# Kernel optimization log

Hardware: AMD Instinct MI355X
Metric: run time of the kernel (lower is better)

The kernel has to match this reference:

```python
import math
import jax
import jax.numpy as jnp
from jax import lax
import numpy as np

D_MODEL = 1024
BATCH = 32
SEQ = 256
DEPTH = 2
DEC_BATCH = 4
DEC_SEQ = 4096
PAST_LEN = 256

GRID_W = 64
D_MIX = D_MODEL
SSM_WIDTH = D_MIX // 4
SSM_CH_PER_GROUP = 16
SSM_GROUPS = SSM_WIDTH // SSM_CH_PER_GROUP
SSM_STATE = 64
NA_WIDTH = D_MIX // 2
NA_HEAD_DIM = 64
NA_HEADS = NA_WIDTH // NA_HEAD_DIM
NA_MAX_ROWS = 8
NA_COLS = 16
GM_WIDTH = D_MIX - SSM_WIDTH - NA_WIDTH
GM_GROUPS = 4
GM_CHUNK = 128
D_FF = 2816
N_MOD = 9
IN_COLS = SSM_WIDTH + 3 * NA_WIDTH + 2 * GM_WIDTH
IN_SPLITS = (SSM_WIDTH, SSM_WIDTH + NA_WIDTH, SSM_WIDTH + 2 * NA_WIDTH, SSM_WIDTH + 3 * NA_WIDTH)
ATTN_Q_BLOCK = 128
RMS_EPS = 1e-6
LN_EPS = 1e-5
NEG_INF = -1e30


def rmsnorm(x, g):
    x32 = x.astype(jnp.float32)
    y = x32 * lax.rsqrt(jnp.mean(x32 * x32, axis=-1, keepdims=True) + RMS_EPS)
    return (y * g.astype(jnp.float32)).astype(x.dtype)


def layernorm(x):
    x32 = x.astype(jnp.float32)
    xc = x32 - jnp.mean(x32, axis=-1, keepdims=True)
    var = jnp.mean(xc * xc, axis=-1, keepdims=True)
    return (xc * lax.rsqrt(var + LN_EPS)).astype(x.dtype)


def modulate(h, shift, scale):
    return h * (1.0 + scale) + shift


def swiglu_ffn(h, w_in, w_out):
    gate, up = jnp.split(h @ w_in, 2, axis=-1)
    return (jax.nn.silu(gate) * up) @ w_out


def adaln(cond, w_ada, b_ada):
    mod = jax.nn.silu(cond) @ w_ada + b_ada
    return mod.reshape(cond.shape[0], N_MOD, D_MODEL)


def _linear_recurrence(e1, e2):
    a1, b1 = e1
    a2, b2 = e2
    return a1 * a2, a2 * b1 + b2


def ssm_mixer(x_ssm, lp, init_state):
    f32 = jnp.float32
    b_, seq_len, _ = x_ssm.shape
    u = x_ssm.astype(f32).reshape(b_, seq_len, SSM_GROUPS, SSM_CH_PER_GROUP)
    uc = u.astype(jnp.complex64)
    y = lp['ssm_d'].astype(f32).reshape(SSM_GROUPS, SSM_CH_PER_GROUP) * u
    finals = []
    for d in range(2):
        reverse = d == 1
        lam = lax.complex(lp['ssm_lambda_re'][d].astype(f32), lp['ssm_lambda_im'][d].astype(f32))
        dt = jnp.exp(lp['ssm_log_dt'][d].astype(f32))[:, None]
        lbar = jnp.exp(lam * dt)
        b_mat = lax.complex(lp['ssm_b_re'][d].astype(f32), lp['ssm_b_im'][d].astype(f32))
        bbar = ((lbar - 1.0) / lam)[..., None] * b_mat
        c_mat = lax.complex(lp['ssm_c_re'][d].astype(f32), lp['ssm_c_im'][d].astype(f32))
        bu = jnp.einsum('gpc,blgc->blgp', bbar, uc)
        if init_state is not None:
            s0 = lax.complex(init_state[:, d, ..., 0].astype(f32), init_state[:, d, ..., 1].astype(f32))
            edge = seq_len - 1 if reverse else 0
            bu = bu.at[:, edge].add(lbar * s0)
        a = jnp.broadcast_to(lbar, bu.shape)
        _, s = lax.associative_scan(_linear_recurrence, (a, bu), axis=1, reverse=reverse)
        y = y + jnp.real(jnp.einsum('gcp,blgp->blgc', c_mat, s))
        if init_state is None:
            fin = s[:, 0] if reverse else s[:, seq_len - 1]
            finals.append(jnp.stack([jnp.real(fin), jnp.imag(fin)], axis=-1))
    y = jax.nn.gelu(y.reshape(b_, seq_len, SSM_WIDTH))
    y = y * jax.nn.sigmoid(y @ lp['ssm_glu_w'].astype(f32) + lp['ssm_glu_b'].astype(f32))
    final_state = jnp.stack(finals, axis=1) if init_state is None else None
    return y.astype(x_ssm.dtype), final_state


def dense_attention(q, k, v):
    b_, s_len, h_, dh = q.shape
    nb = s_len // ATTN_Q_BLOCK
    qb = jnp.moveaxis(q.reshape(b_, nb, ATTN_Q_BLOCK, h_, dh), 1, 0)
    scale = dh ** -0.5

    def block(qi):
        s = jnp.einsum('bqhd,bkhd->bhqk', qi, k).astype(jnp.float32) * scale
        p = jax.nn.softmax(s, axis=-1).astype(v.dtype)
        return jnp.einsum('bhqk,bkhd->bqhd', p, v)

    out = lax.map(block, qb)
    return jnp.moveaxis(out, 0, 1).reshape(b_, s_len, h_ * dh)


def neighbourhood_attention(q, k, v, k_ctx, v_ctx, rpb):
    b_, seq_len, h_, dh = q.shape
    rows = seq_len // GRID_W
    kh = min(NA_MAX_ROWS, rows)
    kw = NA_COLS
    kb = 2 * kw
    nb = GRID_W // kw
    qcol = np.arange(GRID_W).reshape(nb, kw)
    kc0 = np.clip(np.arange(nb) * kw - kw // 2, 0, GRID_W - kb)
    kcol = kc0[:, None] + np.arange(kb)[None, :]
    cs = np.clip(qcol - kw // 2, 0, GRID_W - kw)
    win = (kcol[:, None, :] >= cs[:, :, None]) & (kcol[:, None, :] < cs[:, :, None] + kw)
    dc = np.clip(kcol[:, None, :] - qcol[:, :, None], -(kw - 1), kw - 1) + (kw - 1)
    bias_c = rpb[:, :, dc]
    q_g = q.reshape(b_, rows, GRID_W, h_, dh)
    k_g = k.reshape(b_, rows, GRID_W, h_, dh)
    v_g = v.reshape(b_, rows, GRID_W, h_, dh)
    scale = dh ** -0.5

    def row_block(r):
        rs = jnp.clip(r - kh // 2, 0, rows - kh)
        k_blk = lax.dynamic_slice_in_dim(k_g, rs, kh, axis=1)[:, :, kcol]
        v_blk = lax.dynamic_slice_in_dim(v_g, rs, kh, axis=1)[:, :, kcol]
        q_r = lax.dynamic_index_in_dim(q_g, r, axis=1, keepdims=False).reshape(b_, nb, kw, h_, dh)
        s_win = jnp.einsum('bnqhd,bknchd->bhnqkc', q_r, k_blk).astype(jnp.float32) * scale
        dr = rs + jnp.arange(kh) - r + (NA_MAX_ROWS - 1)
        bias = jnp.transpose(jnp.take(bias_c, dr, axis=1), (0, 2, 3, 1, 4))
        s_win = jnp.where(win[None, None, :, :, None, :], s_win + bias[None].astype(jnp.float32), NEG_INF)
        s_ctx = jnp.einsum('bnqhd,bkhd->bhnqk', q_r, k_ctx).astype(jnp.float32) * scale
        logits = jnp.concatenate([s_win.reshape(b_, h_, nb, kw, kh * kb), s_ctx], axis=-1)
        p = jax.nn.softmax(logits, axis=-1).astype(v.dtype)
        p_win = p[..., :kh * kb].reshape(b_, h_, nb, kw, kh, kb)
        p_ctx = p[..., kh * kb:]
        o = jnp.einsum('bhnqkc,bknchd->bnqhd', p_win, v_blk) + jnp.einsum('bhnqk,bkhd->bnqhd', p_ctx, v_ctx)
        return o.reshape(b_, GRID_W, h_, dh)

    out = lax.map(row_block, jnp.arange(rows))
    return jnp.moveaxis(out, 0, 1).reshape(b_, seq_len, h_ * dh)


def spatial_gating(uv, ws, bs):
    b_, seq_len, _ = uv.shape
    u, v = jnp.split(jax.nn.gelu(uv), 2, axis=-1)
    v = layernorm(v)
    vc = v.reshape(b_, seq_len // GM_CHUNK, GM_CHUNK, GM_GROUPS, GM_WIDTH // GM_GROUPS)
    sp = jnp.einsum('gij,bnjgc->bnigc', ws, vc) + jnp.transpose(bs)[:, :, None]
    return u * sp.reshape(b_, seq_len, GM_WIDTH)


def token_mixing(h, lp, ctx_kv, ssm_init):
    b_, seq_len, _ = h.shape
    x_ssm, q, k, v, uv = jnp.split(h @ lp['w_in'], IN_SPLITS, axis=-1)
    y_ssm, ssm_final = ssm_mixer(x_ssm, lp, ssm_init)
    q = rmsnorm(q.reshape(b_, seq_len, NA_HEADS, NA_HEAD_DIM), lp['na_q_norm'])
    k = rmsnorm(k.reshape(b_, seq_len, NA_HEADS, NA_HEAD_DIM), lp['na_k_norm'])
    v = v.reshape(b_, seq_len, NA_HEADS, NA_HEAD_DIM)
    if ctx_kv is None:
        y_na = dense_attention(q, k, v)
    else:
        y_na = neighbourhood_attention(q, k, v, ctx_kv[0], ctx_kv[1], lp['na_rpb'])
    y_gm = spatial_gating(uv, lp['gm_ws'], lp['gm_bs'])
    out = jnp.concatenate([y_ssm, y_na, y_gm], axis=-1) @ lp['w_out']
    ctx_state = (k, v, ssm_final) if ctx_kv is None else None
    return out, ctx_state


def trunk_layer(x, mod, lp, ctx_kv, ssm_init):
    mod = mod.astype(x.dtype)
    sh1, sc1, g1, sh2, sc2, g2, sh3, sc3, g3 = [mod[:, i][:, None, :] for i in range(N_MOD)]
    h = modulate(rmsnorm(x, lp['norm_ffn1']), sh1, sc1)
    x = x + 0.5 * g1 * swiglu_ffn(h, lp['ffn1_w_in'], lp['ffn1_w_out'])
    h = modulate(rmsnorm(x, lp['norm_mix']), sh2, sc2)
    mix, ctx_state = token_mixing(h, lp, ctx_kv, ssm_init)
    x = x + g2 * mix
    h = modulate(rmsnorm(x, lp['norm_ffn2']), sh3, sc3)
    x = x + 0.5 * g3 * swiglu_ffn(h, lp['ffn2_w_in'], lp['ffn2_w_out'])
    return x, ctx_state


def setup_inputs(seed: int = 0) -> dict:
    key = jax.random.key(seed)
    ks = jax.random.split(key, 40)
    f32 = jnp.float32

    def nrm(k, shape, scale):
        return jax.random.normal(k, shape, f32) * scale

    def gain(k, shape):
        return 1.0 + 0.01 * jax.random.normal(k, shape, f32)

    ssm_shape = (DEPTH, 2, SSM_GROUPS, SSM_STATE)
    n_idx = jnp.arange(SSM_STATE, dtype=f32)
    return {
        'x_prompt': nrm(ks[0], (BATCH, SEQ, D_MODEL), 1.0),
        'x_sample': nrm(ks[1], (DEC_BATCH, DEC_SEQ, D_MODEL), 1.0),
        'c': nrm(ks[2], (DEC_BATCH, D_MODEL), 1.0),
        'cache_k': nrm(ks[3], (DEC_BATCH, DEPTH, PAST_LEN, NA_HEADS, NA_HEAD_DIM), 1.0),
        'cache_v': nrm(ks[4], (DEC_BATCH, DEPTH, PAST_LEN, NA_HEADS, NA_HEAD_DIM), 1.0),
        'state_ssm': nrm(ks[5], (DEC_BATCH, DEPTH, 2, SSM_GROUPS, SSM_STATE, 2), 0.1),
        'c_ctx': nrm(ks[6], (D_MODEL,), 1.0),
        'w_ada': nrm(ks[7], (DEPTH, D_MODEL, N_MOD * D_MODEL), 0.02),
        'b_ada': nrm(ks[8], (DEPTH, N_MOD * D_MODEL), 0.02),
        'norm_ffn1': gain(ks[9], (DEPTH, D_MODEL)),
        'ffn1_w_in': nrm(ks[10], (DEPTH, D_MODEL, 2 * D_FF), D_MODEL ** -0.5),
        'ffn1_w_out': nrm(ks[11], (DEPTH, D_FF, D_MODEL), D_FF ** -0.5),
        'norm_mix': gain(ks[12], (DEPTH, D_MODEL)),
        'w_in': nrm(ks[13], (DEPTH, D_MODEL, IN_COLS), D_MODEL ** -0.5),
        'w_out': nrm(ks[14], (DEPTH, D_MIX, D_MODEL), D_MIX ** -0.5),
        'ssm_lambda_re': -0.5 + nrm(ks[15], ssm_shape, 0.01),
        'ssm_lambda_im': math.pi * n_idx + nrm(ks[16], ssm_shape, 0.01),
        'ssm_log_dt': jax.random.uniform(ks[17], (DEPTH, 2, SSM_GROUPS), f32, math.log(1e-3), math.log(1e-1)),
        'ssm_b_re': nrm(ks[18], (DEPTH, 2, SSM_GROUPS, SSM_STATE, SSM_CH_PER_GROUP), (2 * SSM_CH_PER_GROUP) ** -0.5),
        'ssm_b_im': nrm(ks[19], (DEPTH, 2, SSM_GROUPS, SSM_STATE, SSM_CH_PER_GROUP), (2 * SSM_CH_PER_GROUP) ** -0.5),
        'ssm_c_re': nrm(ks[20], (DEPTH, 2, SSM_GROUPS, SSM_CH_PER_GROUP, SSM_STATE), (2 * SSM_STATE) ** -0.5),
        'ssm_c_im': nrm(ks[21], (DEPTH, 2, SSM_GROUPS, SSM_CH_PER_GROUP, SSM_STATE), (2 * SSM_STATE) ** -0.5),
        'ssm_d': nrm(ks[22], (DEPTH, SSM_WIDTH), 1.0),
        'ssm_glu_w': nrm(ks[23], (DEPTH, SSM_WIDTH, SSM_WIDTH), SSM_WIDTH ** -0.5),
# ... rest of the reference not shown
```

## Files before the change

kernel.hip:

```cpp
#include <hip/hip_runtime.h>
#include <hip/hip_cooperative_groups.h>
#include <cstdio>
#include <cstdint>

typedef unsigned short bf16_t;
namespace {
constexpr int D = 1024, BATCH = 32, SEQ = 256, DEPTH = 2, DB = 4, DSEQ = 4096, PAST = 256;
constexpr int GW = 64, SSMW = 256, NAW = 512, NH = 8, HD = 64, GMW = 256, FF = 2816, NMOD = 9, INC = 2304;
constexpr int SG = 16, SC = 16, SP = 64;
constexpr int MC = BATCH * SEQ, ML = DB * DSEQ, MT = MC + ML;
constexpr size_t MiB = 1u << 20;
constexpr size_t WS_CTL = 0, WS_MOD = 1 * MiB, WS_SSMP = 2 * MiB, WS_CK = 3 * MiB, WS_CVT = 5 * MiB, WS_E = 7 * MiB;
constexpr size_t WS_WSB = 13 * MiB, WS_GLT = 13 * MiB + MiB / 2;
constexpr size_t WS_BMF = 14 * MiB, WS_CFF = 14 * MiB + MiB / 2;
constexpr size_t WS_SHW = MiB + 384 * 1024, WS_ROWSS = 15 * MiB, WS_WN = 15 * MiB + 768 * 1024;
constexpr int SHW_LAYER = 5 * (2 * 2 * FF + INC), SHW_J1 = 5 * 2 * FF, SHW_J2 = 5 * (2 * FF + INC);
constexpr size_t WS_W = 16 * MiB, WS_H = 96 * MiB, WS_ACT = 144 * MiB;
constexpr size_t WS_XSSM = 144 * MiB, WS_Q = 168 * MiB, WS_K = 192 * MiB, WS_VT = 216 * MiB, WS_U = 240 * MiB, WS_VG = 252 * MiB;
constexpr size_t WS_SIN = 264 * MiB, WS_MIX = 276 * MiB, WS_XH2B = 324 * MiB, WS_END = 332 * MiB;
constexpr size_t XH_OUT_OFF = 48 * MiB; constexpr int XH2_SPLIT_PM = 80;
constexpr size_t O_YP = 0, O_YS = (size_t)MC * D, O_CK = (size_t)MT * D, O_CV = O_CK + (size_t)BATCH * DEPTH * SEQ * NAW,
                 O_ST = O_CV + (size_t)BATCH * DEPTH * SEQ * NAW;

__device__ __forceinline__ float bf2f(bf16_t v) { return __uint_as_float(((unsigned)v) << 16); }
__device__ __forceinline__ bf16_t f2bf(float f) { unsigned u = __float_as_uint(f); return (bf16_t)((u + 0x7fffu + ((u >> 16) & 1u)) >> 16); }
__device__ __forceinline__ float silu_f(float x) { return x / (1.f + __expf(-x)); }
__device__ __forceinline__ float gelu_tanh(float x) { const float u = 0.7978845608028654f * (x + 0.044715f * x * x * x); return 0.5f * x * (1.f + tanhf(u)); }
__device__ __forceinline__ int modrow(int m) { return m < MC ? 0 : 1 + (m - MC) / DSEQ; }
__device__ __forceinline__ float wave_sum(float v) {
#pragma unroll
    for (int o = 1; o < 64; o <<= 1) v += __shfl_xor(v, o);
    return v;
}

struct Params {
    const float* in[33];
    float* out;
    unsigned char* ws;
    int ph_lo, ph_hi, rep_mask, pad;
};


template <int OFF> __device__ __forceinline__ unsigned long long karg64() {
    unsigned long long v;
    asm volatile("s_load_dwordx2 %0, %1, %2\n\ts_waitcnt lgkmcnt(0)" : "=s"(v) : "s"(__builtin_amdgcn_kernarg_segment_ptr()), "i"(OFF) : "memory");
    return v;
}
__device__ __forceinline__ int tid_opaque() { int t = threadIdx.x; asm volatile("" : "+v"(t)); return t; }
#define GASP __attribute__((address_space(1)))
#define PIN(i) ((const float*)(const GASP float*)karg64<8 * (i)>())
#define POUT ((float*)(GASP float*)karg64<8 * 33>())
#define PWS ((unsigned char*)(GASP unsigned char*)karg64<8 * 34>())
constexpr int NWAVES = 8, LDS_BYTES = 147456, LDS_CTL_OFF = LDS_BYTES - 64, CW_BAR = 4096;
constexpr size_t WL_STRIDE = 40 * MiB, WO_W1A = 0, WO_W2A = 11 * MiB, WO_WIN = 16 * MiB + MiB / 2, WO_WOUT = 21 * MiB, WO_W1B = 23 * MiB, WO_W2B = 34 * MiB;
enum { PH_PRO = 0, PH_X0 = 1, PH_F1IN = 2, PH_F1OUT, PH_WIN, PH_MIX1, PH_MIXC, PH_MIX2, PH_WOUT, PH_F2IN, PH_F2OUT, PH_PER_LAYER = 9 };
constexpr int NPHASES = 2 + DEPTH * PH_PER_LAYER;
constexpr int PROBE_REP_MASK = 0;


namespace pg8 {
#define PG8_LAS __attribute__((address_space(3)))
typedef unsigned short bf16_t;
typedef short bf16x8 __attribute__((ext_vector_type(8)));
typedef float f32x4 __attribute__((ext_vector_type(4)));
typedef unsigned u32x4 __attribute__((ext_vector_type(4)));
constexpr int BM = 256, BK = 64, HALF = 128, HTB = HALF * BK * 2  , STAGE_BYTES = 8 * HTB, NXCD = 8, WGM = 8;

__host__ __device__ __forceinline__ int lds_byte(int r, int c) { const int st = (r >> 4) * 2 + (c >> 5), rr = r & 15, cc = c & 31, ob = rr * 64 + cc * 2; return st * 1024 + (ob ^ (((ob >> 9) & 1) << 5)); }
__host__ __device__ __forceinline__ void stage_rc(int b, int& R, int& C) { const int st = b / 1024, sb = b % 1024, swz = sb ^ (((sb >> 9) & 1) << 5); R = (st >> 1) * 16 + swz / 64; C = (st & 1) * 32 + (swz % 64) / 2; }
__host__ __device__ __forceinline__ int perm32(int rho) { const int n = rho >> 4, i = rho & 15; return 8 * (i >> 2) + 4 * n + (i & 3); }

struct Unit { int pm, pn, mask; };
struct Gemm { const bf16_t* A; const bf16_t* Bt; int M, N, K; };

struct StaticOrder {
    int nM, nN, nwg, G, c;
    __host__ __device__ void init(int M, int N, int G_, int c_) { nM = M / BM; nN = N / BM; nwg = nM * nN; G = G_; c = c_; }
    __host__ __device__ bool next(int i, Unit& u) const {
        const int rfull = nwg / G, left = nwg - rfull * G;
        long L = (long)i * G + c; u.mask = 3;
        if (i == rfull && left > 0 && 2 * left <= G) { if (c >= 2 * left) return false; L = (long)i * G + (c >> 1); u.mask = 1 << (c & 1); }
        if (L >= nwg) return false;
        int wgid = (int)L; { const int q = nwg / NXCD, r = nwg % NXCD, xcd = wgid % NXCD, off = wgid / NXCD; wgid = (xcd < r ? xcd * (q + 1) : r * (q + 1) + (xcd - r) * q) + off; }
        const int nig = WGM * nN, gid = wgid / nig, fm = gid * WGM, gsz = (nM - fm) < WGM ? (nM - fm) : WGM;
        u.pm = fm + ((wgid % nig) % gsz); u.pn = (wgid % nig) / gsz; return true;
    }
    __device__ __forceinline__ void a_ready(const Unit&) const {}
    __device__ __forceinline__ void done(const Unit&) const {}
};
__device__ __forceinline__ unsigned cvt_pk_bf16(float lo, float hi) { unsigned r; asm volatile("v_cvt_pk_bf16_f32 %0, %1, %2" : "=v"(r) : "v"(lo), "v"(hi)); return r; }

__device__ __forceinline__ float silu_fast(float x) { return x * __builtin_amdgcn_rcpf(1.f + __builtin_amdgcn_exp2f(-1.4426950408889634f * x)); }
__device__ __forceinline__ float gelu_fast(float x) {
    const float u2 = 1.5957691216057308f * (x + 0.044715f * x * x * x);
    return x * __builtin_amdgcn_rcpf(1.f + __builtin_amdgcn_exp2f(-1.4426950408889634f * u2));
}
struct EpiFfnIn {
    static constexpr bool PERM = true, AFTER_DRAIN = false;
    int l, second;
    __device__ __forceinline__ void operator()(const f32x4 (&acc)[2][2][4][2], const Unit& u, int wr, int wc, int fr, int fq) const {
        asm volatile("" : "+v"(fr), "+v"(fq));
        unsigned char* ws = PWS; bf16_t* ACT = (bf16_t*)(ws + WS_ACT);
        const float* rowss = (const float*)(ws + WS_ROWSS) + (size_t)(l * 3 + (second ? 2 : 0)) * MT; const float* shw = (const float*)(ws + WS_SHW) + (size_t)l * SHW_LAYER + (second ? SHW_J2 : 0);
        const int row0 = u.pm * 256 + wr * 64 + fr, col0 = u.pn * 128 + wc * 32 + 8 * fq;
        const float* sp = shw + (size_t)modrow(u.pm * 256) * (2 * FF) + u.pn * 256 + wc * 32 + 8 * fq;
        const f32x4 sg0 = *(const f32x4*)sp, sg1 = *(const f32x4*)(sp + 4), su0 = *(const f32x4*)(sp + 128), su1 = *(const f32x4*)(sp + 132);
#pragma unroll
        for (int ai = 0; ai < 2; ++ai) if ((u.mask >> ai) & 1)
#pragma unroll
            for (int m = 0; m < 4; ++m) {
                const int row = row0 + ai * 128 + m * 16;
                const float ri = rsqrtf(rowss[row] * (1.f / D) + 1e-6f);
                const f32x4 g0 = acc[ai][0][m][0] * ri + sg0, g1 = acc[ai][0][m][1] * ri + sg1, u0 = acc[ai][1][m][0] * ri + su0, u1 = acc[ai][1][m][1] * ri + su1;
                u32x4 w;
                w.x = cvt_pk_bf16(silu_fast(g0[0]) * u0[0], silu_fast(g0[1]) * u0[1]); w.y = cvt_pk_bf16(silu_fast(g0[2]) * u0[2], silu_fast(g0[3]) * u0[3]);
                w.z = cvt_pk_bf16(silu_fast(g1[0]) * u1[0], silu_fast(g1[1]) * u1[1]); w.w = cvt_pk_bf16(silu_fast(g1[2]) * u1[2], silu_fast(g1[3]) * u1[3]);
                *(u32x4*)(ACT + (size_t)row * FF + col0) = w;
            }
    }
};
typedef _Float16 f16x8 __attribute__((ext_vector_type(8)));
typedef _Float16 f16x4 __attribute__((ext_vector_type(4)));
typedef float f32x8 __attribute__((ext_vector_type(8)));
struct EpiRes {
    static constexpr bool PERM = true, AFTER_DRAIN = false;
    int l, kind;
    __device__ __forceinline__ void operator()(const f32x4 (&acc)[2][2][4][2], const Unit& u, int wr, int wc, int fr, int fq) const {
        asm volatile("" : "+v"(fr), "+v"(fq));
        unsigned char* ws = PWS; float* X = POUT;
        const int step = l * 3 + kind;
        const bool out_f32 = step == DEPTH * 3 - 1;
        const GASP unsigned char* rp; GASP unsigned char* wp;
        if (out_f32) rp = (const GASP unsigned char*)(u.pm < XH2_SPLIT_PM ? ws + WS_W : ws + WS_XH2B - (size_t)XH2_SPLIT_PM * 256 * D * 2);
        else rp = (const GASP unsigned char*)X + XH_OUT_OFF;
        if (out_f32) wp = (GASP unsigned char*)X;
        else if (step == DEPTH * 3 - 2) wp = (GASP unsigned char*)(u.pm < XH2_SPLIT_PM ? ws + WS_W : ws + WS_XH2B - (size_t)XH2_SPLIT_PM * 256 * D * 2);
        else wp = (GASP unsigned char*)X + XH_OUT_OFF;
        const int row0 = u.pm * 256 + wr * 64 + fr, mr = modrow(u.pm * 256);
        const float fac = kind == 1 ? 1.f : 0.5f;
        const float* gate = (const float*)(ws + WS_MOD) + ((size_t)l * 5 + mr) * NMOD * D + (kind == 0 ? 2 : kind == 1 ? 5 : 8) * D;
        const int nl = kind == 2 ? l + 1 : l, nn = nl * 3 + (kind == 0 ? 1 : kind == 1 ? 2 : 0);
        const bool wn = nl < DEPTH;
        bf16_t* H = (bf16_t*)(ws + WS_H); const float* wnp = (const float*)(ws + WS_WN) + ((size_t)nn * 5 + mr) * D; float* rowss_next = (float*)(ws + WS_ROWSS) + (size_t)nn * MT;
        f32x4 ga[2], gb[2], wa[2], wb[2];
#pragma unroll
        for (int bj = 0; bj < 2; ++bj) {
            const int col = u.pn * 256 + bj * 128 + wc * 32 + 8 * fq;
            ga[bj] = *(const f32x4*)(gate + col) * fac; gb[bj] = *(const f32x4*)(gate + col + 4) * fac;
            wa[bj] = (f32x4){0.f, 0.f, 0.f, 0.f}; wb[bj] = wa[bj];
            if (wn) { wa[bj] = *(const f32x4*)(wnp + col); wb[bj] = *(const f32x4*)(wnp + col + 4); }
        }
#pragma unroll
        for (int ai = 0; ai < 2; ++ai) if ((u.mask >> ai) & 1)
#pragma unroll
            for (int m = 0; m < 4; ++m) {
                const int row = row0 + ai * 128 + m * 16;
                float ssq = 0.f;
#pragma unroll
                for (int bj = 0; bj < 2; ++bj) {
                    const size_t ro = (size_t)row * D + u.pn * 256 + bj * 128 + wc * 32 + 8 * fq;
                    f32x4 x0, x1;
                    { const f32x8 fv = __builtin_convertvector(*(const GASP f16x8*)((const GASP _Float16*)rp + ro), f32x8); x0 = fv.lo; x1 = fv.hi; }
                    x0 += ga[bj] * acc[ai][bj][m][0]; x1 += gb[bj] * acc[ai][bj][m][1];
                    if (out_f32) { GASP float* x = (GASP float*)wp + ro; *(GASP f32x4*)x = x0; *(GASP f32x4*)(x + 4) = x1; }
                    else { f32x8 fv; fv.lo = x0; fv.hi = x1; *(GASP f16x8*)((GASP _Float16*)wp + ro) = __builtin_convertvector(fv, f16x8); }
                    if (wn) {
                        ssq += ((x0[0] * x0[0] + x0[1] * x0[1]) + (x0[2] * x0[2] + x0[3] * x0[3])) + ((x1[0] * x1[0] + x1[1] * x1[1]) + (x1[2] * x1[2] + x1[3] * x1[3]));
                        const f32x4 h0 = x0 * wa[bj], h1 = x1 * wb[bj];
                        u32x4 w; w.x = cvt_pk_bf16(h0[0], h0[1]); w.y = cvt_pk_bf16(h0[2], h0[3]); w.z = cvt_pk_bf16(h1[0], h1[1]); w.w = cvt_pk_bf16(h1[2], h1[3]);
                        *(u32x4*)(H + ro) = w;
                    }
                }
                if (wn) { ssq += __shfl_xor(ssq, 16); ssq += __shfl_xor(ssq, 32); if (fq == 0) (void)__hip_atomic_fetch_add(rowss_next + row, ssq, __ATOMIC_RELAXED, __HIP_MEMORY_SCOPE_AGENT); }
            }
    }
};
struct EpiWin {
    static constexpr bool PERM = true, AFTER_DRAIN = false;
    int l;
    __device__ __forceinline__ void operator()(f32x4 (&acc)[2][2][4][2], const Unit& u, int wr, int wc, int fr, int fq) const {
        asm volatile("" : "+v"(fr), "+v"(fq));
        unsigned char* ws = PWS; float* out = POUT; const float* qn = PIN(25) + l * HD; const float* kn = PIN(26) + l * HD;
        const float* rowss = (const float*)(ws + WS_ROWSS) + (size_t)(l * 3 + 1) * MT; const float* shw = (const float*)(ws + WS_SHW) + (size_t)l * SHW_LAYER + SHW_J1;
        const int row0 = u.pm * 256 + wr * 64 + fr, pn = u.pn;
        {
            const float* sp = shw + (size_t)modrow(u.pm * 256) * INC + pn * 256 + wc * 32 + 8 * fq;
            f32x4 sv[2][2];
#pragma unroll
            for (int bj = 0; bj < 2; ++bj) { sv[bj][0] = *(const f32x4*)(sp + bj * 128); sv[bj][1] = *(const f32x4*)(sp + bj * 128 + 4); }
#pragma unroll
            for (int ai = 0; ai < 2; ++ai) if ((u.mask >> ai) & 1)
#pragma unroll
                for (int m = 0; m < 4; ++m) {
                    const float ri = rsqrtf(rowss[row0 + ai * 128 + m * 16] * (1.f / D) + 1e-6f);
#pragma unroll
                    for (int bj = 0; bj < 2; ++bj) { acc[ai][bj][m][0] = acc[ai][bj][m][0] * ri + sv[bj][0]; acc[ai][bj][m][1] = acc[ai][bj][m][1] * ri + sv[bj][1]; }
                }
        }
        float* XS = (float*)(ws + WS_XSSM); bf16_t* Q = (bf16_t*)(ws + WS_Q); bf16_t* K = (bf16_t*)(ws + WS_K); bf16_t* VT = (bf16_t*)(ws + WS_VT); bf16_t* U = (bf16_t*)(ws + WS_U); bf16_t* VG = (bf16_t*)(ws + WS_VG);
        float* ock = out + O_CK; float* ocv = out + O_CV;
        if (pn == 0) {
#pragma unroll
            for (int ai = 0; ai < 2; ++ai) if ((u.mask >> ai) & 1)
#pragma unroll
                for (int m = 0; m < 4; ++m)
#pragma unroll
                    for (int bj = 0; bj < 2; ++bj) { float* o = XS + (size_t)(row0 + ai * 128 + m * 16) * SSMW + bj * 128 + wc * 32 + 8 * fq;
                        *(f32x4*)o = acc[ai][bj][m][0]; *(f32x4*)(o + 4) = acc[ai][bj][m][1]; }
// ... 616 lines not shown
            }
        }
#pragma unroll
        for (int t = 0; t < NT; ++t) {
            const size_t rowq = (size_t)MC + (size_t)b * DSEQ + (R0 + rl0 + 2 * t) * GW + qcol;
            attn_store(MIX + rowq * D + SSMW + h * HD + 4 * q4, ls[t], o[t]);
        }
    }
    __syncthreads();
}
constexpr int GT_STRIDE = 136;
__device__ __forceinline__ void gate_phase(LAS unsigned char* lds, int l, int first, int stride) {
    const int tid = tid_opaque(), lane = tid & 63, wave = __builtin_amdgcn_readfirstlane(tid >> 6), r = lane & 15, q4 = lane >> 4;
    LAS bf16_t* vt = (LAS bf16_t*)lds;
    const bf16_t* VG = (const bf16_t*)(PWS + WS_VG); const bf16_t* U = (const bf16_t*)(PWS + WS_U);
    const bf16_t* wsb = (const bf16_t*)(PWS + WS_WSB) + (size_t)l * 4 * 128 * 128;
    const float* bs = PIN(29) + (size_t)l * 4 * 128;
    bf16_t* MIX = (bf16_t*)(PWS + WS_MIX);
    for (int it = first; it < MT / 128; it += stride) {
        const size_t base = (size_t)it * 128;
        const int i = wave * 16 + r;
        bf16x8 bfrag[4][4];
#pragma unroll
        for (int g = 0; g < 4; ++g)
#pragma unroll
            for (int ks = 0; ks < 4; ++ks) bfrag[g][ks] = ldg8(wsb + ((size_t)g * 128 + i) * 128 + 8 * q4 + 32 * ks);
        __syncthreads();
        {
            const int t = tid >> 2, qc = tid & 3;
            const u32x4* vr = (const u32x4*)(VG + (base + t) * GMW + 64 * qc);
            u32x4 raw[8];
#pragma unroll
            for (int j = 0; j < 8; ++j) raw[j] = vr[j];
            float x[64]; float sm = 0.f;
#pragma unroll
            for (int j = 0; j < 8; ++j)
#pragma unroll
                for (int e = 0; e < 4; ++e) { x[8 * j + 2 * e] = __uint_as_float(raw[j][e] << 16); x[8 * j + 2 * e + 1] = __uint_as_float(raw[j][e] & 0xffff0000u); sm += x[8 * j + 2 * e] + x[8 * j + 2 * e + 1]; }
            sm += __shfl_xor(sm, 1); sm += __shfl_xor(sm, 2);
            const float mean = sm * (1.f / GMW);
            float sq = 0.f;
#pragma unroll
            for (int c = 0; c < 64; ++c) { x[c] -= mean; sq += x[c] * x[c]; }
            sq += __shfl_xor(sq, 1); sq += __shfl_xor(sq, 2);
            const float rstd = rsqrtf(sq * (1.f / GMW) + 1e-5f);
#pragma unroll
            for (int c = 0; c < 64; ++c) vt[(64 * qc + c) * GT_STRIDE + t] = f2bf(x[c] * rstd);
        }
        __syncthreads();
#pragma unroll
        for (int g = 0; g < 4; ++g) {
            f32x4 acc[4];
            uint2 uu[4];
#pragma unroll
            for (int ct = 0; ct < 4; ++ct) { acc[ct] = (f32x4){0.f, 0.f, 0.f, 0.f}; uu[ct] = *(const uint2*)(U + (base + i) * GMW + g * 64 + ct * 16 + 4 * q4); }
            const float bsv = bs[g * 128 + i];
#pragma unroll
            for (int ks = 0; ks < 4; ++ks)
#pragma unroll
                for (int ct = 0; ct < 4; ++ct) {
                    const bf16x8 afrag = *(const LAS bf16x8*)(vt + (g * 64 + ct * 16 + r) * GT_STRIDE + 32 * ks + 8 * q4);
                    acc[ct] = __builtin_amdgcn_mfma_f32_16x16x32_bf16(afrag, bfrag[g][ks], acc[ct], 0, 0, 0);
                }
#pragma unroll
            for (int ct = 0; ct < 4; ++ct) {
                const int ch = g * 64 + ct * 16 + 4 * q4;
                const float u0 = __uint_as_float(uu[ct].x << 16), u1 = __uint_as_float(uu[ct].x & 0xffff0000u), u2 = __uint_as_float(uu[ct].y << 16), u3 = __uint_as_float(uu[ct].y & 0xffff0000u);
                uint2 w; w.x = pg8::cvt_pk_bf16(u0 * (acc[ct][0] + bsv), u1 * (acc[ct][1] + bsv)); w.y = pg8::cvt_pk_bf16(u2 * (acc[ct][2] + bsv), u3 * (acc[ct][3] + bsv));
                *(uint2*)(MIX + (base + i) * D + SSMW + NAW + ch) = w;
            }
        }
    }
    __syncthreads();
}
constexpr int CH = 64, NCHUNK = MT / CH;
constexpr int BU_STRIDE = 132, SB_STRIDE = 136, YB_STRIDE = 264;
constexpr int SSM_WAVE_BYTES = 16 * BU_STRIDE * 4 + 16 * SB_STRIDE * 2, SSM_YB_OFF = NWAVES * SSM_WAVE_BYTES;
static_assert(SSM_WAVE_BYTES % 16 == 0 && SSM_YB_OFF + CH * YB_STRIDE * 2 <= LDS_CTL_OFF, "ssm lds map");
__device__ __forceinline__ float2 cmul(float2 a, float2 b) { return make_float2(a.x * b.x - a.y * b.y, a.x * b.y + a.y * b.x); }
__device__ __forceinline__ float2 cfma(float2 a, float2 b, float2 c) { return make_float2(fmaf(a.x, b.x, fmaf(-a.y, b.y, c.x)), fmaf(a.x, b.y, fmaf(a.y, b.x, c.y))); }
__device__ __forceinline__ void ssm_load_bm(bf16x8 (&bm)[8], const bf16x8* BMFg, int lane) {
#pragma unroll
    for (int tau = 0; tau < 8; ++tau) bm[tau] = BMFg[tau * 64 + lane];
}
__device__ __forceinline__ bf16x8 ssm_load_u(const float* XS, size_t trow0, int g, int r, int q4) {
    const f32x4* src = (const f32x4*)(XS + (trow0 + r) * SSMW + g * SC + 8 * (q4 & 1));
    const f32x4 a = src[0], b = src[1];
    const float u[8] = {a[0], a[1], a[2], a[3], b[0], b[1], b[2], b[3]};
    u32x4 w; unsigned ww[4];
#pragma unroll
    for (int i = 0; i < 4; ++i) {
        const unsigned hp = pg8::cvt_pk_bf16(u[2 * i], u[2 * i + 1]);
        const unsigned lp = pg8::cvt_pk_bf16(u[2 * i] - __uint_as_float(hp << 16), u[2 * i + 1] - __uint_as_float(hp & 0xffff0000u));
        ww[i] = (q4 & 2) ? lp : hp;
    }
    w.x = ww[0]; w.y = ww[1]; w.z = ww[2]; w.w = ww[3];
    return __builtin_bit_cast(bf16x8, w);
}
__device__ __forceinline__ void ssm_bu_to_lds(LAS float* bul, const bf16x8 (&bm)[8], const bf16x8 uf, int r, int q4) {
#pragma unroll
    for (int tau = 0; tau < 8; ++tau) {
        const f32x4 d = __builtin_amdgcn_mfma_f32_16x16x32_bf16(bm[tau], uf, (f32x4){0.f, 0.f, 0.f, 0.f}, 0, 0, 0);
        *(LAS f32x4*)(bul + r * BU_STRIDE + 16 * tau + 4 * q4) = d;
    }
}
template <int DIR> __device__ __forceinline__ void ssm_dir_a(const bf16x8 (&uf)[4], LAS float* bul, const float2* LB, float2* E, int l, int g, int ci, int lane, int r, int q4) {
    constexpr int d = DIR;
    const int pbase = ((l * 2 + d) * SG + g) * SP;
    const float2 lb = LB[pbase + lane];
    bf16x8 bm[8]; ssm_load_bm(bm, (const bf16x8*)(PWS + WS_BMF) + (size_t)((l * 2 + d) * SG + g) * 8 * 64, lane);
    float2 s = make_float2(0.f, 0.f);
    const LAS float* brd = bul + 2 * lane;
#pragma unroll
    for (int si = 0; si < 4; ++si) {
        ssm_bu_to_lds(bul, bm, uf[d ? 3 - si : si], r, q4);
#pragma unroll
        for (int step = 0; step < 16; ++step) { const f32x2 bv2 = *(const LAS f32x2*)(brd + (d ? 15 - step : step) * BU_STRIDE); s = cfma(lb, s, make_float2(bv2[0], bv2[1])); }
    }
    E[((size_t)ci * 2 + d) * SG * SP + g * SP + lane] = s;
}
__device__ __forceinline__ void ssm_pass_a(LAS unsigned char* lds, int l, int vcu, int G) {
    const int tid = tid_opaque(), lane = tid & 63, wave = __builtin_amdgcn_readfirstlane(tid >> 6), r = lane & 15, q4 = lane >> 4;
    LAS float* bul = (LAS float*)(lds + wave * SSM_WAVE_BYTES);
    const float* XS = (const float*)(PWS + WS_XSSM);
    const float2* LB = (const float2*)(PWS + WS_SSMP); const float2* BB = (const float2*)(PWS + WS_SSMP + 64 * 1024);
    float2* E = (float2*)(PWS + WS_E);
    for (int ci = vcu; ci < NCHUNK; ci += G) {
#pragma unroll 1
        for (int gi = 0; gi < 2; ++gi) {
            const int g = wave * 2 + gi;
            bf16x8 uf[4];
#pragma unroll
            for (int sub = 0; sub < 4; ++sub) uf[sub] = ssm_load_u(XS, (size_t)ci * CH + sub * 16, g, r, q4);
            ssm_dir_a<0>(uf, bul, LB, E, l, g, ci, lane, r, q4);
            ssm_dir_a<1>(uf, bul, LB, E, l, g, ci, lane, r, q4);
        }
    }
}
__device__ __forceinline__ void ssm_carry(int l, int vcu, int G) {
    const int tid = tid_opaque(), lane = tid & 63, wave = __builtin_amdgcn_readfirstlane(tid >> 6);
    const float2* LB = (const float2*)(PWS + WS_SSMP);
    const float2* E = (const float2*)(PWS + WS_E); float2* SIN = (float2*)(PWS + WS_SIN);
    const float* st0 = PIN(5);
    for (int wi = wave * G + vcu; wi < (BATCH + DB) * 2 * SG; wi += G * NWAVES) {
        const bool lat = wi < DB * 2 * SG;
        const int w2 = lat ? wi : wi - DB * 2 * SG, g = w2 % SG, d = (w2 / SG) & 1, sq = w2 / (2 * SG);
        const int nC = lat ? DSEQ / CH : SEQ / CH, cbase = lat ? MC / CH + sq * (DSEQ / CH) : sq * (SEQ / CH);
        float2 lt = LB[((l * 2 + d) * SG + g) * SP + lane];
#pragma unroll
        for (int i = 0; i < 6; ++i) lt = cmul(lt, lt);
        float2 s = make_float2(0.f, 0.f);
        if (lat) { const float* st = st0 + (((((size_t)sq * DEPTH + l) * 2 + d) * SG + g) * SP + lane) * 2; s = make_float2(st[0], st[1]); }
        const size_t off = (size_t)d * SG * SP + g * SP + lane, cs = (size_t)2 * SG * SP;
        if (d == 0) {
#pragma unroll 16
            for (int k = 0; k < nC; ++k) { const float2 e = E[(size_t)(cbase + k) * cs + off]; SIN[(size_t)(cbase + k) * cs + off] = s; s = cfma(lt, s, e); }
        } else {
#pragma unroll 16
            for (int k = nC - 1; k >= 0; --k) { const float2 e = E[(size_t)(cbase + k) * cs + off]; SIN[(size_t)(cbase + k) * cs + off] = s; s = cfma(lt, s, e); }
        }
    }
}
template <int DIR> __device__ __forceinline__ void ssm_dir_b(f32x4 (&yg)[4], const bf16x8 (&uf)[4], LAS float* bul, LAS bf16_t* sbw, const float2* LB, const float2* SIN,
                                                          int l, int g, int ci, bool lat, int sq, bool edge_chunk, int lane, int r, int q4) {
    constexpr int d = DIR;
    const int pbase = ((l * 2 + d) * SG + g) * SP;
    const float2 lb = LB[pbase + lane];
    float2 s = SIN[((size_t)ci * 2 + d) * SG * SP + g * SP + lane];
    bf16x8 bm[8]; ssm_load_bm(bm, (const bf16x8*)(PWS + WS_BMF) + (size_t)((l * 2 + d) * SG + g) * 8 * 64, lane);
    bf16x8 cf[4];
    { const bf16x8* cff = (const bf16x8*)(PWS + WS_CFF) + (size_t)((l * 2 + d) * SG + g) * 4 * 64 + lane;
#pragma unroll
      for (int ks = 0; ks < 4; ++ks) cf[ks] = cff[ks * 64]; }
    const LAS float* brd = bul + 2 * lane; LAS bf16_t* swr = sbw + 2 * lane; const LAS bf16_t* srd = sbw + r * SB_STRIDE + 8 * q4;
#pragma unroll
    for (int si = 0; si < 4; ++si) {
        constexpr int dummy = 0; (void)dummy;
        const int sub = d ? 3 - si : si;
        ssm_bu_to_lds(bul, bm, uf[sub], r, q4);
        f32x2 buv[16];
#pragma unroll
        for (int step = 0; step < 16; ++step) buv[step] = *(const LAS f32x2*)(brd + (d ? 15 - step : step) * BU_STRIDE);
#pragma unroll
        for (int step = 0; step < 16; ++step) { s = cfma(lb, s, make_float2(buv[step][0], buv[step][1]));
            *(LAS unsigned*)(swr + (d ? 15 - step : step) * SB_STRIDE) = pg8::cvt_pk_bf16(s.x, s.y); }
#pragma unroll
        for (int ks = 0; ks < 4; ++ks) {
            const bf16x8 sf = *(const LAS bf16x8*)(srd + 32 * ks);
            yg[sub] = __builtin_amdgcn_mfma_f32_16x16x32_bf16(cf[ks], sf, yg[sub], 0, 0, 0);
        }
    }
    if (!lat && edge_chunk) { float* o = POUT + O_ST + (((((size_t)sq * DEPTH + l) * 2 + d) * SG + g) * SP + lane) * 2; o[0] = s.x; o[1] = s.y; }
}
__device__ __forceinline__ void ssm_group_b(f32x4 (&yg)[4], LAS float* bul, LAS bf16_t* sbw, LAS bf16_t* yb, const float* XS, const float2* LB, const float2* BB, const float2* SIN,
                                            int l, int g, int ci, bool lat, int sq, bool first_chunk, bool last_chunk, int lane, int r, int q4) {
#pragma unroll
    for (int s = 0; s < 4; ++s) yg[s] = (f32x4){0.f, 0.f, 0.f, 0.f};
    bf16x8 uf[4];
#pragma unroll
    for (int sub = 0; sub < 4; ++sub) uf[sub] = ssm_load_u(XS, (size_t)ci * CH + sub * 16, g, r, q4);
    ssm_dir_b<0>(yg, uf, bul, sbw, LB, SIN, l, g, ci, lat, sq, last_chunk, lane, r, q4);
    ssm_dir_b<1>(yg, uf, bul, sbw, LB, SIN, l, g, ci, lat, sq, first_chunk, lane, r, q4);
    const f32x4 dv = *(const f32x4*)(PIN(22) + l * SSMW + g * SC + 4 * q4);
#pragma unroll
    for (int sub = 0; sub < 4; ++sub) {
        const int t = sub * 16 + r;
        const f32x4 u = *(const f32x4*)(XS + ((size_t)ci * CH + t) * SSMW + g * SC + 4 * q4);
#pragma unroll
        for (int i = 0; i < 4; ++i) yg[sub][i] = pg8::gelu_fast(fmaf(dv[i], u[i], yg[sub][i]));
        u32x2 w; w[0] = pg8::cvt_pk_bf16(yg[sub][0], yg[sub][1]); w[1] = pg8::cvt_pk_bf16(yg[sub][2], yg[sub][3]);
        *(LAS u32x2*)(yb + t * YB_STRIDE + g * SC + 4 * q4) = w;
    }
}
__device__ __forceinline__ void ssm_pass_b(LAS unsigned char* lds, int l, int vcu, int G) {
    const int tid = tid_opaque(), lane = tid & 63, wave = __builtin_amdgcn_readfirstlane(tid >> 6), r = lane & 15, q4 = lane >> 4;
    LAS float* bul = (LAS float*)(lds + wave * SSM_WAVE_BYTES);
    LAS bf16_t* sbw = (LAS bf16_t*)(lds + wave * SSM_WAVE_BYTES + 16 * BU_STRIDE * 4);
    LAS bf16_t* yb = (LAS bf16_t*)(lds + SSM_YB_OFF);
    const float* XS = (const float*)(PWS + WS_XSSM);
    const float2* LB = (const float2*)(PWS + WS_SSMP); const float2* BB = (const float2*)(PWS + WS_SSMP + 64 * 1024);
    const float2* SIN = (const float2*)(PWS + WS_SIN);
    const bf16_t* glt = (const bf16_t*)(PWS + WS_GLT) + (size_t)l * SSMW * SSMW;
    bf16_t* MIX = (bf16_t*)(PWS + WS_MIX);
    for (int ci = vcu; ci < NCHUNK; ci += G) {
        const bool lat = ci >= MC / CH;
        const int sq = lat ? (ci - MC / CH) / (DSEQ / CH) : ci / (SEQ / CH);
        const int nC = lat ? DSEQ / CH : SEQ / CH, cbase = lat ? MC / CH + sq * (DSEQ / CH) : sq * (SEQ / CH), k = ci - cbase;
        __syncthreads();
        f32x4 yg0[4], yg1[4];
        ssm_group_b(yg0, bul, sbw, yb, XS, LB, BB, SIN, l, wave * 2 + 0, ci, lat, sq, k == 0, k == nC - 1, lane, r, q4);
        ssm_group_b(yg1, bul, sbw, yb, XS, LB, BB, SIN, l, wave * 2 + 1, ci, lat, sq, k == 0, k == nC - 1, lane, r, q4);
        __syncthreads();
        f32x4 z[2][4];
#pragma unroll
        for (int a = 0; a < 2; ++a)
#pragma unroll
            for (int b = 0; b < 4; ++b) z[a][b] = (f32x4){0.f, 0.f, 0.f, 0.f};
#pragma unroll 2
        for (int ks = 0; ks < 8; ++ks) {
            bf16x8 af[2], bfv[4];
#pragma unroll
            for (int a = 0; a < 2; ++a) af[a] = ldg8(glt + (size_t)(wave * 32 + a * 16 + r) * SSMW + 32 * ks + 8 * q4);
#pragma unroll
            for (int b = 0; b < 4; ++b) bfv[b] = *(const LAS bf16x8*)(yb + (b * 16 + r) * YB_STRIDE + 32 * ks + 8 * q4);
#pragma unroll
            for (int a = 0; a < 2; ++a)
#pragma unroll
                for (int b = 0; b < 4; ++b) z[a][b] = __builtin_amdgcn_mfma_f32_16x16x32_bf16(af[a], bfv[b], z[a][b], 0, 0, 0);
        }
        const float* gb = PIN(24) + l * SSMW;
#pragma unroll
        for (int a = 0; a < 2; ++a) {
            const int n = wave * 32 + a * 16 + 4 * q4;
            const f32x4 bv = *(const f32x4*)(gb + n);
#pragma unroll
            for (int b = 0; b < 4; ++b) {
                const f32x4 yv = a ? yg1[b] : yg0[b];
                float o[4];
#pragma unroll
                for (int i = 0; i < 4; ++i) o[i] = yv[i] * __builtin_amdgcn_rcpf(1.f + __builtin_amdgcn_exp2f(-1.4426950408889634f * (z[a][b][i] + bv[i])));
                uint2 w; w.x = pg8::cvt_pk_bf16(o[0], o[1]); w.y = pg8::cvt_pk_bf16(o[2], o[3]);
                *(uint2*)(MIX + ((size_t)ci * CH + b * 16 + r) * D + n) = w;
            }
        }
    }
    __syncthreads();
}

#define XB_TMO      128
#define XB_XCNT(j)  (256  + 64 * (j))
#define XB_XSUB(j)  (1280 + 64 * (j))
#define XB_XGEN(j)  (2304 + 64 * (j))
#define XB_TOP      3328
#define XB_TOPGEN   3392
#define XCD_BAR_WORDS 3456
#define XB_SPIN_CAP (1u << 18)

__device__ __forceinline__ unsigned xb_ld(unsigned* p)              { return __hip_atomic_load(p, __ATOMIC_RELAXED, __HIP_MEMORY_SCOPE_AGENT); }
__device__ __forceinline__ unsigned xb_add(unsigned* p, unsigned v) { return __hip_atomic_fetch_add(p, v, __ATOMIC_RELAXED, __HIP_MEMORY_SCOPE_AGENT); }
__device__ __forceinline__ unsigned xb_xcc_id() { return (unsigned)__builtin_amdgcn_s_getreg((3 << 11) | 20) & 0xFu; }
#define XB_SPIN(cond, bar) do { unsigned _sp = 0; while (cond) { __builtin_amdgcn_s_sleep(1); \
    if ((++_sp & 255u) == 0u) { if (xb_ld(&(bar)[XB_TMO])) break; if (_sp > XB_SPIN_CAP) { atomicAdd(&(bar)[XB_TMO], 1u); break; } } } } while (0)

struct XcdBarrier {
    unsigned* bar; unsigned x;
    volatile LAS unsigned* st;
};

__device__ __forceinline__ XcdBarrier xcd_barrier_post(unsigned* bar, volatile LAS unsigned* st) {
    XcdBarrier b; b.bar = bar; b.x = xb_xcc_id(); b.st = st;
    if (threadIdx.x == 0) (void)xb_add(&bar[XB_XCNT(b.x)], 1u);
    return b;
}
__device__ __forceinline__ void xcd_barrier_complete(unsigned* bar, unsigned x, unsigned& nloc, unsigned& nx) {
    const unsigned G = gridDim.x * gridDim.y * gridDim.z;
    unsigned sum, cnt, mine, sp = 0u;
    for (;;) {
        sum = 0u; cnt = 0u; mine = 0u;
#pragma unroll
        for (unsigned j = 0; j < 16; ++j) { const unsigned c = xb_ld(&bar[XB_XCNT(j)]); sum += c; cnt += (c > 0u) ? 1u : 0u; mine = (j == x) ? c : mine; }
        if (sum == G) break;
        __builtin_amdgcn_s_sleep(1);
        if ((++sp & 255u) == 0u) { if (xb_ld(&bar[XB_TMO])) break; if (sp > XB_SPIN_CAP) { atomicAdd(&bar[XB_TMO], 1u); break; } }
    }
    nloc = mine > 0u ? mine : 1u; nx = cnt > 0u ? cnt : 1u;
}

__device__ __forceinline__ void xcd_barrier(const XcdBarrier& b) {
    asm volatile("s_waitcnt vmcnt(0)" ::: "memory");
    __syncthreads();
    if (threadIdx.x == 0) {
        unsigned* bar = b.bar;
        __builtin_amdgcn_s_waitcnt(0);
        unsigned nloc = b.st[0], nx = b.st[1];
        if (nloc == 0u) { xcd_barrier_complete(bar, b.x, nloc, nx); b.st[0] = nloc; b.st[1] = nx; }
        const unsigned old = xb_add(&bar[XB_XSUB(b.x)], 1u);
        const unsigned gen = old / nloc;
        if (old + 1u == (gen + 1u) * nloc) {
            __builtin_amdgcn_fence(__ATOMIC_RELEASE, "agent");
            asm volatile("s_waitcnt vmcnt(0)" ::: "memory");
            const unsigned og = xb_add(&bar[XB_TOP], 1u);
            const unsigned tg = og / nx;
            if (og + 1u == (tg + 1u) * nx) xb_add(&bar[XB_TOPGEN], 1u);
            else XB_SPIN(xb_ld(&bar[XB_TOPGEN]) == tg, bar);
            __builtin_amdgcn_fence(__ATOMIC_ACQUIRE, "agent");
            xb_add(&bar[XB_XGEN(b.x)], 1u);
            asm volatile("s_waitcnt vmcnt(0)" ::: "memory");
        } else {
            XB_SPIN(xb_ld(&bar[XB_XGEN(b.x)]) == gen, bar);
            __builtin_amdgcn_fence(__ATOMIC_ACQUIRE, "agent");
            asm volatile("s_waitcnt vmcnt(0)" ::: "memory");
        }
    }
    __syncthreads();
}

#define PHASE_FN __device__ __forceinline__
PHASE_FN void ph_prologue(LAS unsigned char* lds, int vcu, int G) { prologue_phase(lds, vcu, G); }
PHASE_FN void ph_x0(int vcu, int G) { x0_phase(vcu, G); }
PHASE_FN void ph_ffn_in(LAS unsigned char* lds, int l, int second, int G, int bx) {
    unsigned char* wl = PWS + WS_W + (size_t)l * WL_STRIDE;
    pg8::Gemm g{(const bf16_t*)(PWS + WS_H), (const bf16_t*)(wl + (second ? WO_W1B : WO_W1A)), MT, 2 * FF, D};
    pg8::StaticOrder S; S.init(MT, 2 * FF, G, bx);
    pg8::EpiFfnIn E{l, second};
    pg8::gemm_phase<pg8::EpiFfnIn, pg8::StaticOrder, true, true>(lds, g, S, E);
}
PHASE_FN void ph_res(LAS unsigned char* lds, int l, int kind, int G, int bx) {
    unsigned char* wl = PWS + WS_W + (size_t)l * WL_STRIDE;
    const bool wo = kind == 1;
    pg8::Gemm g{(const bf16_t*)(PWS + (wo ? WS_MIX : WS_ACT)), (const bf16_t*)(wl + (kind == 0 ? WO_W2A : wo ? WO_WOUT : WO_W2B)), MT, D, wo ? D : FF};
    pg8::StaticOrder S; S.init(MT, D, G, bx);
    pg8::EpiRes E{l, kind};
    pg8::gemm_phase<pg8::EpiRes, pg8::StaticOrder, true, true>(lds, g, S, E);
}
PHASE_FN void ph_win(LAS unsigned char* lds, int l, int G, int bx) {
    unsigned char* wl = PWS + WS_W + (size_t)l * WL_STRIDE;
    pg8::Gemm g{(const bf16_t*)(PWS + WS_H), (const bf16_t*)(wl + WO_WIN), MT, INC, D};
    pg8::StaticOrder S; S.init(MT, INC, G, bx);
    pg8::EpiWin E{l};
    pg8::gemm_phase<pg8::EpiWin, pg8::StaticOrder, true, true>(lds, g, S, E);
}
PHASE_FN void ph_mix1(LAS unsigned char* lds, int l, int vcu, int G, int sub) {
    for (int i = 0; i <= ((sub >> 0) & 1); ++i) ssm_pass_a(lds, l, vcu, G);
    for (int i = 0; i <= ((sub >> 1) & 1); ++i) attn_ctx_phase(lds, vcu, G);
    for (int i = 0; i <= ((sub >> 2) & 1); ++i) attn_na_phase(lds, l, vcu, G);
    (void)sub;
}
PHASE_FN void ph_mixc(int l, int vcu, int G) { ssm_carry(l, vcu, G); }
PHASE_FN void ph_mix2(LAS unsigned char* lds, int l, int vcu, int G) {
    if (G >= 2 && NCHUNK > G && NCHUNK <= 2 * G) { const int h0 = NCHUNK - G; gate_phase(lds, l, vcu >= h0 ? vcu - h0 : MT, G - h0); }
    else gate_phase(lds, l, vcu, G);
    ssm_pass_b(lds, l, vcu, G);
}

__global__ void __launch_bounds__(NWAVES * 64, 2) mega(Params p) {
    extern __shared__ __attribute__((aligned(16))) unsigned char lds_raw[];
    LAS unsigned char* lds = (LAS unsigned char*)lds_raw;
    const int G = gridDim.x, bx = blockIdx.x;
    const int vcu = (G % 8 == 0) ? (bx % 8) * (G / 8) + bx / 8 : bx;
    {
        volatile LAS unsigned* st0 = (volatile LAS unsigned*)(lds + LDS_CTL_OFF);
        if (threadIdx.x < 16) st0[threadIdx.x] = 0u;
        __syncthreads();
        (void)xcd_barrier_post((unsigned*)(PWS + WS_CTL) + CW_BAR, st0);
    }
    for (int ph = p.ph_lo, rep = 0; ph < p.ph_hi;) {
        int Gp = G, vp = vcu, bp = bx; asm volatile("" : "+s"(Gp), "+s"(vp), "+s"(bp));
        if (ph == PH_PRO) { ph_prologue(lds, vp, Gp); }
        else if (ph == PH_X0) { ph_x0(vp, Gp); }
        else {
            const int l = (ph - 2) / PH_PER_LAYER, q = (ph - 2) % PH_PER_LAYER + 2;
            if (q == PH_F1IN) ph_ffn_in(lds, l, 0, Gp, bp);
            else if (q == PH_F2IN) ph_ffn_in(lds, l, 1, Gp, bp);
            else if (q == PH_F1OUT) ph_res(lds, l, 0, Gp, bp);
            else if (q == PH_WOUT) ph_res(lds, l, 1, Gp, bp);
            else if (q == PH_F2OUT) ph_res(lds, l, 2, Gp, bp);
            else if (q == PH_WIN) ph_win(lds, l, Gp, bp);
            else if (q == PH_MIX1) ph_mix1(lds, l, vp, Gp, p.rep_mask >> 16);
            else if (q == PH_MIXC) ph_mixc(l, vp, Gp);
            else if (q == PH_MIX2) ph_mix2(lds, l, vp, Gp);
        }
        const int kind = ph < 2 ? ph : (ph - 2) % PH_PER_LAYER + 2;
        const bool again = rep == 0 && ((p.rep_mask >> kind) & 1);
        if (again || ph + 1 < p.ph_hi) {
            if (ph == PH_PRO) cooperative_groups::this_grid().sync();
            else { XcdBarrier bar; bar.bar = (unsigned*)(PWS + WS_CTL) + CW_BAR; bar.x = xb_xcc_id(); bar.st = (volatile LAS unsigned*)(lds + LDS_CTL_OFF); xcd_barrier(bar); }
        }
        if (again) rep = 1; else { rep = 0; ++ph; }
    }
}
}

extern "C" void kernel_launch(void* const* d_in, const int* in_sizes, int n_in, void* d_out, int out_size, void* d_ws, size_t ws_size, hipStream_t stream) {
    static int grid = 0;
    if (grid == 0) {
        if (n_in != 33 || ws_size < WS_END) { fprintf(stderr, "kernel_launch: unexpected n_in %d / ws_size %zu\n", n_in, ws_size); grid = -1; return; }
        int dev = 0, cus = 0;
        if (hipGetDevice(&dev) != hipSuccess || hipDeviceGetAttribute(&cus, hipDeviceAttributeMultiprocessorCount, dev) != hipSuccess) { grid = -1; return; }
        if (hipFuncSetAttribute((const void*)mega, hipFuncAttributeMaxDynamicSharedMemorySize, LDS_BYTES) != hipSuccess) { fprintf(stderr, "hipFuncSetAttribute failed\n"); grid = -1; return; }
        grid = cus;
    }
    if (grid < 0) return;
    Params p{};
    for (int i = 0; i < 33; ++i) p.in[i] = (const float*)d_in[i];
    p.out = (float*)d_out; p.ws = (unsigned char*)d_ws;
    p.ph_lo = 0; p.ph_hi = NPHASES; p.rep_mask = PROBE_REP_MASK;
    if (hipMemsetAsync((char*)d_ws + WS_CTL, 0, WS_MOD + (size_t)DEPTH * 5 * NMOD * D * 4, stream) != hipSuccess) { fprintf(stderr, "memset of control words failed\n"); return; }
    void* args[] = {&p};
    const hipError_t e = hipLaunchCooperativeKernel((const void*)mega, dim3(grid), dim3(NWAVES * 64), args, LDS_BYTES, stream);
    if (e != hipSuccess) fprintf(stderr, "cooperative launch failed: %s (grid %d)\n", hipGetErrorString(e), grid);
}
```

Measured before the change: 2.658 ms.

## Merge SSM carry into mix phase with counter-based pass-A dependency

```diff
diff --git a/kernel.hip b/kernel.hip
--- a/kernel.hip
+++ b/kernel.hip
@@ -51,9 +51,9 @@
 #define PIN(i) ((const float*)(const GASP float*)karg64<8 * (i)>())
 #define POUT ((float*)(GASP float*)karg64<8 * 33>())
 #define PWS ((unsigned char*)(GASP unsigned char*)karg64<8 * 34>())
-constexpr int NWAVES = 8, LDS_BYTES = 147456, LDS_CTL_OFF = LDS_BYTES - 64, CW_BAR = 4096;
+constexpr int NWAVES = 8, LDS_BYTES = 147456, LDS_CTL_OFF = LDS_BYTES - 64, CW_BAR = 4096, CW_PASSA = 1024, CW_PASSA_TOP = 3200;
 constexpr size_t WL_STRIDE = 40 * MiB, WO_W1A = 0, WO_W2A = 11 * MiB, WO_WIN = 16 * MiB + MiB / 2, WO_WOUT = 21 * MiB, WO_W1B = 23 * MiB, WO_W2B = 34 * MiB;
-enum { PH_PRO = 0, PH_X0 = 1, PH_F1IN = 2, PH_F1OUT, PH_WIN, PH_MIX1, PH_MIXC, PH_MIX2, PH_WOUT, PH_F2IN, PH_F2OUT, PH_PER_LAYER = 9 };
+enum { PH_PRO = 0, PH_X0 = 1, PH_F1IN = 2, PH_F1OUT, PH_WIN, PH_MIX1, PH_MIX2, PH_WOUT, PH_F2IN, PH_F2OUT, PH_PER_LAYER = 8 };
 constexpr int NPHASES = 2 + DEPTH * PH_PER_LAYER;
 constexpr int PROBE_REP_MASK = 0;
 
@@ -976,12 +976,21 @@
         float2 s = make_float2(0.f, 0.f);
         if (lat) { const float* st = st0 + (((((size_t)sq * DEPTH + l) * 2 + d) * SG + g) * SP + lane) * 2; s = make_float2(st[0], st[1]); }
         const size_t off = (size_t)d * SG * SP + g * SP + lane, cs = (size_t)2 * SG * SP;
-        if (d == 0) {
-#pragma unroll 16
-            for (int k = 0; k < nC; ++k) { const float2 e = E[(size_t)(cbase + k) * cs + off]; SIN[(size_t)(cbase + k) * cs + off] = s; s = cfma(lt, s, e); }
+        if (lat) {
+#pragma unroll 1
+            for (int k0 = 0; k0 < DSEQ / CH; k0 += 32) {
+                float2 e[32];
+#pragma unroll
+                for (int k = 0; k < 32; ++k) e[k] = E[(size_t)(cbase + (d ? DSEQ / CH - 1 - (k0 + k) : k0 + k)) * cs + off];
+#pragma unroll
+                for (int k = 0; k < 32; ++k) { SIN[(size_t)(cbase + (d ? DSEQ / CH - 1 - (k0 + k) : k0 + k)) * cs + off] = s; s = cfma(lt, s, e[k]); }
+            }
         } else {
-#pragma unroll 16
-            for (int k = nC - 1; k >= 0; --k) { const float2 e = E[(size_t)(cbase + k) * cs + off]; SIN[(size_t)(cbase + k) * cs + off] = s; s = cfma(lt, s, e); }
+            float2 e[SEQ / CH];
+#pragma unroll
+            for (int k = 0; k < SEQ / CH; ++k) e[k] = E[(size_t)(cbase + (d ? SEQ / CH - 1 - k : k)) * cs + off];
+#pragma unroll
+            for (int k = 0; k < SEQ / CH; ++k) { SIN[(size_t)(cbase + (d ? SEQ / CH - 1 - k : k)) * cs + off] = s; s = cfma(lt, s, e[k]); }
         }
     }
 }
@@ -1159,6 +1168,26 @@
     __syncthreads();
 }
 
+__device__ __forceinline__ void passa_arrive(LAS unsigned char* lds, int l) {
+    asm volatile("s_waitcnt vmcnt(0)" ::: "memory");
+    __syncthreads();
+    if (threadIdx.x == 0) {
+        unsigned* ctl = (unsigned*)(PWS + WS_CTL); volatile LAS unsigned* st = (volatile LAS unsigned*)(lds + LDS_CTL_OFF);
+        const unsigned nloc = st[0], x = xb_xcc_id();
+        const unsigned old = xb_add(&ctl[CW_PASSA + 64 * (16 * l + (int)x)], 1u);
+        if (old + 1u == nloc) { __builtin_amdgcn_fence(__ATOMIC_RELEASE, "agent"); asm volatile("s_waitcnt vmcnt(0)" ::: "memory"); xb_add(&ctl[CW_PASSA_TOP + 64 * l], 1u); }
+    }
+}
+__device__ __forceinline__ void passa_wait(LAS unsigned char* lds, int l) {
+    if (threadIdx.x == 0) {
+        unsigned* ctl = (unsigned*)(PWS + WS_CTL); volatile LAS unsigned* st = (volatile LAS unsigned*)(lds + LDS_CTL_OFF);
+        const unsigned nx = st[1];
+        XB_SPIN(xb_ld(&ctl[CW_PASSA_TOP + 64 * l]) < nx, ctl + CW_BAR);
+        __builtin_amdgcn_fence(__ATOMIC_ACQUIRE, "agent"); asm volatile("s_waitcnt vmcnt(0)" ::: "memory");
+    }
+    __syncthreads();
+}
+
 #define PHASE_FN __device__ __forceinline__
 PHASE_FN void ph_prologue(LAS unsigned char* lds, int vcu, int G) { prologue_phase(lds, vcu, G); }
 PHASE_FN void ph_x0(int vcu, int G) { x0_phase(vcu, G); }
@@ -1186,11 +1215,12 @@
 }
 PHASE_FN void ph_mix1(LAS unsigned char* lds, int l, int vcu, int G, int sub) {
     for (int i = 0; i <= ((sub >> 0) & 1); ++i) ssm_pass_a(lds, l, vcu, G);
+    passa_arrive(lds, l);
     for (int i = 0; i <= ((sub >> 1) & 1); ++i) attn_ctx_phase(lds, vcu, G);
     for (int i = 0; i <= ((sub >> 2) & 1); ++i) attn_na_phase(lds, l, vcu, G);
     (void)sub;
-}
-PHASE_FN void ph_mixc(int l, int vcu, int G) { ssm_carry(l, vcu, G); }
+    passa_wait(lds, l); ssm_carry(l, vcu, G);
+}
 PHASE_FN void ph_mix2(LAS unsigned char* lds, int l, int vcu, int G) {
     if (G >= 2 && NCHUNK > G && NCHUNK <= 2 * G) { const int h0 = NCHUNK - G; gate_phase(lds, l, vcu >= h0 ? vcu - h0 : MT, G - h0); }
     else gate_phase(lds, l, vcu, G);
@@ -1221,7 +1251,6 @@
             else if (q == PH_F2OUT) ph_res(lds, l, 2, Gp, bp);
             else if (q == PH_WIN) ph_win(lds, l, Gp, bp);
             else if (q == PH_MIX1) ph_mix1(lds, l, vp, Gp, p.rep_mask >> 16);
-            else if (q == PH_MIXC) ph_mixc(l, vp, Gp);
             else if (q == PH_MIX2) ph_mix2(lds, l, vp, Gp);
         }
         const int kind = ph < 2 ? ph : (ph - 2) % PH_PER_LAYER + 2;
```

Result: faster. 2.602 ms (median of 2 runs) (-2.1%).
